# Kernel optimization log

Hardware: AMD Instinct MI355X
Metric: run time of the kernel (lower is better)

## Reference

```python
import math, functools
import jax, jax.numpy as jnp
from jax import lax

D_MODEL = 2048
BATCH = 1
SEQ = 8192
DEPTH = 1
DEC_BATCH = 128
DEC_SEQ = 1

D_MIX = D_MODEL
D_RNN = D_MIX // 2
N_RNN_BLOCKS = 16
RNN_BLOCK = D_RNN // N_RNN_BLOCKS
RNN_CONV = 4
LRU_C = 8.0
N_HEADS = 8
HEAD_DIM = 128
N_KV = 2
GROUP = N_HEADS // N_KV
D_ATTN = N_HEADS * HEAD_DIM
WINDOW = 128
BLOCK = 128
NUM_BUCKETS = 32
MAX_DISTANCE = 128
D_FF = 3 * D_MODEL
FFN_CONV = 3
N_META = 16
EPS = 1e-6
NEG = -1e30
D_IN = 2 * D_RNN + D_ATTN + 2 * N_KV * HEAD_DIM


def rmsnorm(x, g):
    xf = x.astype(jnp.float32)
    y = xf * lax.rsqrt(jnp.mean(xf * xf, axis=-1, keepdims=True) + EPS)
    return (y * g.astype(jnp.float32)).astype(x.dtype)


def causal_dwconv(x_hist, w, b):
    width = w.shape[0]
    t = x_hist.shape[1] - width + 1
    out = b
    for j in range(width):
        out = out + x_hist[:, j:j + t] * w[j]
    return out


def _lin_comb(left, right):
    a1, b1 = left
    a2, b2 = right
    return a1 * a2, a2 * b1 + b2


def rglru(xc, h0, gate_a_w, gate_a_b, gate_x_w, gate_x_b, rnn_lambda):
    bsz, t, _ = xc.shape
    xb = xc.reshape(bsz, t, N_RNN_BLOCKS, RNN_BLOCK)
    r = jax.nn.sigmoid((jnp.einsum('btnc,ncd->btnd', xb, gate_a_w).reshape(bsz, t, D_RNN) + gate_a_b).astype(jnp.float32))
    i = jax.nn.sigmoid((jnp.einsum('btnc,ncd->btnd', xb, gate_x_w).reshape(bsz, t, D_RNN) + gate_x_b).astype(jnp.float32))
    log_a = -LRU_C * r * jax.nn.softplus(-rnn_lambda.astype(jnp.float32))
    a = jnp.exp(log_a)
    b = jnp.sqrt(-jnp.expm1(2.0 * log_a)) * i * xc.astype(jnp.float32)
    a_cum, b_cum = lax.associative_scan(_lin_comb, (a, b), axis=1)
    h = a_cum * h0.astype(jnp.float32)[:, None] + b_cum
    return h.astype(xc.dtype), h[:, -1].astype(xc.dtype)


def rel_bucket(d):
    d = jnp.maximum(d, 0)
    exact = NUM_BUCKETS // 2
    large = exact + (jnp.log(jnp.maximum(d, 1).astype(jnp.float32) / exact)
                     / math.log(MAX_DISTANCE / exact) * (NUM_BUCKETS - exact)).astype(jnp.int32)
    large = jnp.minimum(large, NUM_BUCKETS - 1)
    return jnp.where(d < exact, d, large)


def rel_bias(d, table):
    q, s = d.shape
    bias = table[rel_bucket(d)].astype(jnp.float32)
    return bias.reshape(q, s, N_KV, GROUP).transpose(2, 3, 0, 1)


def sink_softmax(logits, sinks):
    sink = jnp.broadcast_to(sinks.astype(jnp.float32).reshape(N_KV, GROUP, 1, 1), logits.shape[:-1] + (1,))
    p = jax.nn.softmax(jnp.concatenate([logits, sink], axis=-1), axis=-1)
    return p[..., :-1]


def window_attn_prompt(q, k, v, sinks, table):
    bsz, t = q.shape[:2]
    p_front = (-N_META) % BLOCK
    p_end = (-(t + p_front)) % BLOCK
    pad = ((0, 0), (p_front, p_end), (0, 0), (0, 0))
    qp, kp, vp = jnp.pad(q, pad), jnp.pad(k, pad), jnp.pad(v, pad)
    tp = t + p_front + p_end
    nb = tp // BLOCK
    qb = qp.reshape(bsz, nb, BLOCK, N_KV, GROUP, HEAD_DIM)
    kb = kp.reshape(bsz, nb, BLOCK, N_KV, HEAD_DIM)
    vb = vp.reshape(bsz, nb, BLOCK, N_KV, HEAD_DIM)
    shift = ((0, 0), (1, 0), (0, 0), (0, 0), (0, 0))
    kk = jnp.concatenate([jnp.pad(kb, shift)[:, :-1], kb], axis=2)
    vv = jnp.concatenate([jnp.pad(vb, shift)[:, :-1], vb], axis=2)
    qi = jnp.arange(BLOCK)
    sj = jnp.arange(2 * BLOCK)
    d = BLOCK + qi[:, None] - sj[None, :]
    band = (d >= 0) & (d < WINDOW)
    kidx = jnp.arange(nb)[:, None] * BLOCK - BLOCK + sj[None, :]
    mask = band[None] & (kidx >= p_front)[:, None, :]
    logits = jnp.einsum('bnqkgd,bnskd->bnkgqs', qb, kk).astype(jnp.float32) * (HEAD_DIM ** -0.5)
    logits = logits + rel_bias(d, table)
    logits = jnp.where(mask[None, :, None, None], logits, NEG)
    p = sink_softmax(logits, sinks)
    out = jnp.einsum('bnkgqs,bnskd->bnqkgd', p.astype(v.dtype), vv).reshape(bsz, tp, D_ATTN)
    return out[:, p_front:p_front + t], k[:, -WINDOW:], v[:, -WINDOW:]


def window_attn_sample(q, k, v, k_buf, v_buf, sinks, table):
    bsz, s = q.shape[:2]
    kk = jnp.concatenate([k_buf, k], axis=1)
    vv = jnp.concatenate([v_buf, v], axis=1)
    d = (WINDOW + jnp.arange(s))[:, None] - jnp.arange(WINDOW + s)[None, :]
    mask = (d >= 0) & (d < WINDOW)
    qg = q.reshape(bsz, s, N_KV, GROUP, HEAD_DIM)
    logits = jnp.einsum('bqkgd,bskd->bkgqs', qg, kk).astype(jnp.float32) * (HEAD_DIM ** -0.5)
    logits = logits + rel_bias(d, table)
    logits = jnp.where(mask, logits, NEG)
    p = sink_softmax(logits, sinks)
    out = jnp.einsum('bkgqs,bskd->bqkgd', p.astype(v.dtype), vv).reshape(bsz, s, D_ATTN)
    return out, kk[:, -WINDOW:], vv[:, -WINDOW:]


def decoder_layer(x, rnn_conv_hist, rnn_h0, ffn_hist, attn_fn,
                  norm_mix, w_in, rnn_conv_w, rnn_conv_b, gate_a_w, gate_a_b, gate_x_w, gate_x_b,
                  rnn_lambda, norm_rnn_out, norm_attn_out, w_out,
                  norm_ffn, w_up, w_gate, ffn_conv_w, ffn_conv_b, w_down):
    bsz, t, _ = x.shape
    h = rmsnorm(x, norm_mix)
    z = h @ w_in
    o1 = D_RNN
    o2 = o1 + D_RNN
    o3 = o2 + D_ATTN
    o4 = o3 + N_KV * HEAD_DIM
    xr, gr, q, k, v = z[..., :o1], z[..., o1:o2], z[..., o2:o3], z[..., o3:o4], z[..., o4:]
    xr_hist = jnp.concatenate([rnn_conv_hist, xr], axis=1)
    xc = causal_dwconv(xr_hist, rnn_conv_w, rnn_conv_b)
    y_rnn, h_last = rglru(xc, rnn_h0, gate_a_w, gate_a_b, gate_x_w, gate_x_b, rnn_lambda)
    y_rnn = y_rnn * jax.nn.gelu(gr)
    y_attn, k_state, v_state = attn_fn(q.reshape(bsz, t, N_HEADS, HEAD_DIM),
                                       k.reshape(bsz, t, N_KV, HEAD_DIM),
                                       v.reshape(bsz, t, N_KV, HEAD_DIM))
    mix = jnp.concatenate([rmsnorm(y_rnn, norm_rnn_out), rmsnorm(y_attn, norm_attn_out)], axis=-1)
    x = x + mix @ w_out
    h2 = rmsnorm(x, norm_ffn)
    u = h2 @ w_up
    u_hist = jnp.concatenate([ffn_hist, u], axis=1)
    uc = causal_dwconv(u_hist, ffn_conv_w, ffn_conv_b)
    x = x + (jax.nn.gelu(uc) * (h2 @ w_gate)) @ w_down
    return x, xr_hist[:, -(RNN_CONV - 1):], h_last, k_state, v_state, u_hist[:, -(FFN_CONV - 1):]


def setup_inputs(seed: int = 0) -> dict:
    key = jax.random.key(seed)
    ks = jax.random.split(key, 32)
    f32 = jnp.float32
    nrm = lambda k, shape, s: jax.random.normal(k, shape, f32) * s
    u = jax.random.uniform(ks[10], (DEPTH, D_RNN), f32, 0.9, 0.999)
    s_gate = u ** (1.0 / LRU_C)
    rnn_lambda = jnp.log(s_gate) - jnp.log1p(-s_gate)
    return {
        "x_prompt": nrm(ks[0], (BATCH, SEQ, D_MODEL), 1.0),
        "x_sample": nrm(ks[1], (DEC_BATCH, DEC_SEQ, D_MODEL), 1.0),
        "state_rnn_conv": nrm(ks[2], (DEPTH, DEC_BATCH, RNN_CONV - 1, D_RNN), 1.0),
        "state_rnn_h": nrm(ks[3], (DEPTH, DEC_BATCH, D_RNN), 0.5),
        "cache_k_win": nrm(ks[4], (DEPTH, DEC_BATCH, WINDOW, N_KV, HEAD_DIM), 1.0),
        "cache_v_win": nrm(ks[5], (DEPTH, DEC_BATCH, WINDOW, N_KV, HEAD_DIM), 1.0),
        "state_ffn_conv": nrm(ks[6], (DEPTH, DEC_BATCH, FFN_CONV - 1, D_FF), 1.0),
        "meta_tokens": nrm(ks[7], (N_META, D_MODEL), 1.0),
        "rel_bias_table": nrm(ks[8], (NUM_BUCKETS, N_HEADS), 0.5),
        "norm_mix": 1.0 + nrm(ks[9], (DEPTH, D_MODEL), 0.02),
        "w_in": nrm(ks[11], (DEPTH, D_MODEL, D_IN), D_MODEL ** -0.5),
        "rnn_conv_w": nrm(ks[12], (DEPTH, RNN_CONV, D_RNN), RNN_CONV ** -0.5),
        "rnn_conv_b": nrm(ks[13], (DEPTH, D_RNN), 0.01),
        "gate_a_w": nrm(ks[14], (DEPTH, N_RNN_BLOCKS, RNN_BLOCK, RNN_BLOCK), RNN_BLOCK ** -0.5),
        "gate_a_b": nrm(ks[15], (DEPTH, D_RNN), 0.01),
        "gate_x_w": nrm(ks[16], (DEPTH, N_RNN_BLOCKS, RNN_BLOCK, RNN_BLOCK), RNN_BLOCK ** -0.5),
        "gate_x_b": nrm(ks[17], (DEPTH, D_RNN), 0.01),
        "rnn_lambda": rnn_lambda,
        "attn_sinks": nrm(ks[18], (DEPTH, N_HEADS), 0.5),
        "norm_rnn_out": 1.0 + nrm(ks[19], (DEPTH, D_RNN), 0.02),
        "norm_attn_out": 1.0 + nrm(ks[20], (DEPTH, D_ATTN), 0.02),
        "w_out": nrm(ks[21], (DEPTH, D_MIX, D_MODEL), D_MIX ** -0.5),
        "norm_ffn": 1.0 + nrm(ks[22], (DEPTH, D_MODEL), 0.02),
        "w_up": nrm(ks[23], (DEPTH, D_MODEL, D_FF), D_MODEL ** -0.5),
        "w_gate": nrm(ks[24], (DEPTH, D_MODEL, D_FF), D_MODEL ** -0.5),
        "ffn_conv_w": nrm(ks[25], (DEPTH, FFN_CONV, D_FF), FFN_CONV ** -0.5),
        "ffn_conv_b": nrm(ks[26], (DEPTH, D_FF), 0.01),
        "w_down": nrm(ks[27], (DEPTH, D_FF, D_MODEL), D_FF ** -0.5),
        "norm_final": 1.0 + nrm(ks[28], (D_MODEL,), 0.02),
    }


def reference(x_prompt, x_sample, state_rnn_conv, state_rnn_h, cache_k_win, cache_v_win, state_ffn_conv,
              meta_tokens, rel_bias_table, norm_mix, w_in, rnn_conv_w, rnn_conv_b,
              gate_a_w, gate_a_b, gate_x_w, gate_x_b, rnn_lambda, attn_sinks,
              norm_rnn_out, norm_attn_out, w_out, norm_ffn, w_up, w_gate,
              ffn_conv_w, ffn_conv_b, w_down, norm_final):
    dt = x_prompt.dtype
    meta = jnp.broadcast_to(meta_tokens.astype(dt)[None], (x_prompt.shape[0], N_META, D_MODEL))
    xp = jnp.concatenate([meta, x_prompt], axis=1)
    xs = x_sample
    bp = xp.shape[0]
    p_states = ([], [], [], [], [])
    s_states = ([], [], [], [], [])
    for l in range(DEPTH):
        lw = (norm_mix[l], w_in[l], rnn_conv_w[l], rnn_conv_b[l], gate_a_w[l], gate_a_b[l],
              gate_x_w[l], gate_x_b[l], rnn_lambda[l], norm_rnn_out[l], norm_attn_out[l], w_out[l],
              norm_ffn[l], w_up[l], w_gate[l], ffn_conv_w[l], ffn_conv_b[l], w_down[l])
        attn_p = functools.partial(window_attn_prompt, sinks=attn_sinks[l], table=rel_bias_table)
        xp, *ps = decoder_layer(xp,
                                jnp.zeros((bp, RNN_CONV - 1, D_RNN), dt),
                                jnp.zeros((bp, D_RNN), dt),
                                jnp.zeros((bp, FFN_CONV - 1, D_FF), dt),
                                attn_p, *lw)
        attn_s = functools.partial(window_attn_sample, k_buf=cache_k_win[l], v_buf=cache_v_win[l],
                                   sinks=attn_sinks[l], table=rel_bias_table)
        xs, *ss = decoder_layer(xs, state_rnn_conv[l], state_rnn_h[l], state_ffn_conv[l], attn_s, *lw)
        for lst, val in zip(p_states, ps):
            lst.append(val)
        for lst, val in zip(s_states, ss):
            lst.append(val)
    y_prompt = rmsnorm(xp, norm_final)[:, N_META:]
    y_sample = rmsnorm(xs, norm_final)
    return (y_prompt, y_sample,
            jnp.stack(p_states[0]), jnp.stack(p_states[1]), jnp.stack(p_states[2]),
            jnp.stack(p_states[3]), jnp.stack(p_states[4]),
            jnp.stack(s_states[0]), jnp.stack(s_states[1]), jnp.stack(s_states[2]),
            jnp.stack(s_states[3]), jnp.stack(s_states[4]))
```

## Files before the change

### kernel.hip

```cpp
#include <hip/hip_runtime.h>
#include <hip/hip_cooperative_groups.h>
#include <cstdio>
#include <cstdint>
#include <cstring>

constexpr int D = 2048, NBIG = 8192, NMETA = 16, NSAMP = 128, TP = NBIG + NMETA  ;
constexpr int MROWS = NBIG + NMETA + NSAMP  , MP = 8448  ;
constexpr int DRNN = 1024, DATT = 1024, DIN = 3584, DFF = 6144, HD = 128, NH = 8, NKV = 2, WIN = 128;
constexpr int ZC_XR = 0, ZC_GR = 1024, ZC_Q = 2048, ZC_K = 3072, ZC_V = 3328;
constexpr int ROW_META = NBIG, ROW_SAMP = NBIG + NMETA;
constexpr float EPS = 1e-6f;
__host__ __device__ __forceinline__ int tok2row(int t) { return t >= NMETA ? t - NMETA : ROW_META + t; }

constexpr size_t O_Y = 0, O_YS = 16777216, O_PRC = 17039360, O_PRH = 17042432, O_PK = 17043456, O_PV = 17076224, O_PFC = 17108992,
                 O_SRC = 17121280, O_SRH = 17514496, O_SK = 17645568, O_SV = 21839872, O_SFC = 26034176, O_END = 27607040;

typedef unsigned short bf16_t;
typedef float f32x4 __attribute__((ext_vector_type(4)));
typedef float f32x2 __attribute__((ext_vector_type(2)));
typedef unsigned u32x4 __attribute__((ext_vector_type(4)));
typedef unsigned u32x2 __attribute__((ext_vector_type(2)));

__device__ __forceinline__ float bf2f(bf16_t b) { return __uint_as_float(((unsigned)b) << 16); }
__device__ __forceinline__ unsigned f2bf(float f) { unsigned u = __float_as_uint(f); return (u + 0x7fffu + ((u >> 16) & 1u)) >> 16; }
__device__ __forceinline__ unsigned pk2(float lo, float hi) { return f2bf(lo) | (f2bf(hi) << 16); }
template <int XM> __device__ __forceinline__ float swz_xor(float v) {
    return __int_as_float(__builtin_amdgcn_ds_swizzle(__float_as_int(v), (XM << 10) | 0x1f)); }
__device__ __forceinline__ float sum_x32(float v) { auto r = __builtin_amdgcn_permlane32_swap(__float_as_uint(v), __float_as_uint(v), false, false); return __uint_as_float(r[0]) + __uint_as_float(r[1]); }
__device__ __forceinline__ float max_x32(float v) { auto r = __builtin_amdgcn_permlane32_swap(__float_as_uint(v), __float_as_uint(v), false, false); return fmaxf(__uint_as_float(r[0]), __uint_as_float(r[1])); }
__device__ __forceinline__ float wave_sum(float v) {
    v += swz_xor<1>(v); v += swz_xor<2>(v); v += swz_xor<4>(v); v += swz_xor<8>(v); v += swz_xor<16>(v);
    return sum_x32(v);
}
__device__ __forceinline__ float wave_max(float v) {
    v = fmaxf(v, swz_xor<1>(v)); v = fmaxf(v, swz_xor<2>(v)); v = fmaxf(v, swz_xor<4>(v)); v = fmaxf(v, swz_xor<8>(v)); v = fmaxf(v, swz_xor<16>(v));
    return max_x32(v);
}
__device__ __forceinline__ float gelu_tanh(float x) {
    const float e = __builtin_amdgcn_exp2f(x * (1.0f + 0.044715f * x * x) * (-2.3022081985f));
    return x * __builtin_amdgcn_rcpf(1.0f + e);
}
__device__ __forceinline__ float sigmoid_f(float x) { return __builtin_amdgcn_rcpf(1.0f + __builtin_amdgcn_exp2f(x * (-1.4426950409f))); }

struct RowMap { float* out; float* xs; };
__device__ __forceinline__ float* xrow_ptr(const RowMap& R, int row) {
    if (row < NBIG) return R.out + O_Y + (size_t)row * D;
    if (row < ROW_SAMP) return R.xs + (size_t)(row - ROW_META) * D;
    if (row < MROWS) return R.out + O_YS + (size_t)(row - ROW_SAMP) * D;
    return nullptr;
}
struct XIn { const float* xp; const float* meta; const float* xsamp; };
__device__ __forceinline__ const float* xin_ptr(const XIn& X, int row) {
    if (row < NBIG) return X.xp + (size_t)row * D;
    if (row < ROW_SAMP) return X.meta + (size_t)(row - ROW_META) * D;
    if (row < MROWS) return X.xsamp + (size_t)(row - ROW_SAMP) * D;
    return nullptr;
}
namespace pg8 {
#define PG8_LAS __attribute__((address_space(3)))
typedef unsigned short bf16_t;
typedef short bf16x8 __attribute__((ext_vector_type(8)));
typedef float f32x4 __attribute__((ext_vector_type(4)));
typedef unsigned u32x4 __attribute__((ext_vector_type(4)));
constexpr int BM = 256, BK = 64, HALF = 128, HTB = HALF * BK * 2  , STAGE_BYTES = 8 * HTB, NXCD = 8, WGM = 8;

__host__ __device__ __forceinline__ int lds_byte(int r, int c) { const int st = (r >> 4) * 2 + (c >> 5), rr = r & 15, cc = c & 31, ob = rr * 64 + cc * 2; return st * 1024 + (ob ^ (((ob >> 9) & 1) << 5)); }
__host__ __device__ __forceinline__ void stage_rc(int b, int& R, int& C) { const int st = b / 1024, sb = b % 1024, swz = sb ^ (((sb >> 9) & 1) << 5); R = (st >> 1) * 16 + swz / 64; C = (st & 1) * 32 + (swz % 64) / 2; }
__host__ __device__ __forceinline__ int perm32(int rho) { const int n = rho >> 4, i = rho & 15; return 8 * (i >> 2) + 4 * n + (i & 3); }

struct Unit { int pm, pn; };
struct Gemm { const bf16_t* A; const bf16_t* Bt; int M, N, K; };

struct StaticOrder {
    int nM, nN, nwg, G, c;
    __host__ __device__ void init(int M, int N, int G_, int c_) { nM = M / BM; nN = N / BM; nwg = nM * nN; G = G_; c = c_; }
    __host__ __device__ bool next(int i, Unit& u) const {
        const long L = (long)i * G + c; if (L >= nwg) return false;
        int wgid = (int)L; { const int q = nwg / NXCD, r = nwg % NXCD, xcd = wgid % NXCD, off = wgid / NXCD; wgid = (xcd < r ? xcd * (q + 1) : r * (q + 1) + (xcd - r) * q) + off; }
        const int nig = WGM * nN, gid = wgid / nig, fm = gid * WGM, gsz = (nM - fm) < WGM ? (nM - fm) : WGM;
        u.pm = fm + ((wgid % nig) % gsz); u.pn = (wgid % nig) / gsz; return true;
    }
    __device__ __forceinline__ void a_ready(const Unit&) const {}
    __device__ __forceinline__ void done(const Unit&) const {}
};

__device__ __forceinline__ unsigned cvt_pk_bf16(float lo, float hi) { unsigned r; asm volatile("v_cvt_pk_bf16_f32 %0, %1, %2" : "=v"(r) : "v"(lo), "v"(hi)); return r; }

struct EpiZ {
    static constexpr bool PERM = true, AFTER_DRAIN = false, MIDK = false;
    bf16_t* O; int ldc;
    __device__ __forceinline__ void operator()(const f32x4 (&acc)[2][2][4][2], const Unit& u, int wr, int wc, int fr, int fq) const {
        const int row0 = u.pm * BM + wr * 64 + fr, col0 = u.pn * BM + wc * 32 + 8 * fq;
#pragma unroll
        for (int ai = 0; ai < 2; ++ai)
#pragma unroll
            for (int m = 0; m < 4; ++m) { bf16_t* rowp = O + (size_t)(row0 + ai * HALF + m * 16) * ldc + col0;
#pragma unroll
                for (int bj = 0; bj < 2; ++bj) { const f32x4 v0 = acc[ai][bj][m][0], v1 = acc[ai][bj][m][1];
                    u32x4 w; w.x = cvt_pk_bf16(v0[0], v0[1]); w.y = cvt_pk_bf16(v0[2], v0[3]); w.z = cvt_pk_bf16(v1[0], v1[1]); w.w = cvt_pk_bf16(v1[2], v1[3]);
                    *(u32x4*)(rowp + bj * HALF) = w; } }
    }
};

struct EpiRes {
    static constexpr bool PERM = false, AFTER_DRAIN = false, MIDK = false;
    RowMap R; XIn X; int mode; int pad_;
    __device__ __forceinline__ void operator()(const f32x4 (&acc)[2][2][4][2], const Unit& u, int wr, int wc, int fr, int fq) const {
        const int col0 = u.pn * BM + wc * 32 + 4 * fq;
#pragma unroll
        for (int ai = 0; ai < 2; ++ai)
#pragma unroll
            for (int m = 0; m < 4; ++m) {
                const int row = u.pm * BM + ai * HALF + wr * 64 + m * 16 + fr;
                float* d = xrow_ptr(R, row);
                if (d) {
                    const float* b = mode == 0 ? xin_ptr(X, row) : d;
#pragma unroll
                    for (int bj = 0; bj < 2; ++bj)
#pragma unroll
                        for (int n = 0; n < 2; ++n) { const int off = col0 + bj * HALF + n * 16; *(f32x4*)(d + off) = *(const f32x4*)(b + off) + acc[ai][bj][m][n]; }
                }
            }
    }
};


struct EpiOut {
    static constexpr bool PERM = false, AFTER_DRAIN = false, MIDK = true;
    RowMap R; XIn X; bf16_t* X1b; const float* ssa; float* ss1;
    __device__ __forceinline__ void mid(f32x4 (&acc)[2][2][4][2], const Unit& u, int wr, int wc, int fr, int fq) const {
#pragma unroll
        for (int ai = 0; ai < 2; ++ai)
#pragma unroll
            for (int m = 0; m < 4; ++m) {
                const int row = u.pm * BM + ai * HALF + wr * 64 + m * 16 + fr;
                const float f = row < MROWS ? 1.0f / sqrtf(ssa[row] * (1.0f / DATT) + EPS) : 0.f;
#pragma unroll
                for (int bj = 0; bj < 2; ++bj)
#pragma unroll
                    for (int n = 0; n < 2; ++n) acc[ai][bj][m][n] *= f;
            }
    }
    __device__ __forceinline__ void operator()(const f32x4 (&acc)[2][2][4][2], const Unit& u, int wr, int wc, int fr, int fq) const {
        const int col0 = u.pn * BM + wc * 32 + 4 * fq;
#pragma unroll
        for (int ai = 0; ai < 2; ++ai)
#pragma unroll
            for (int m = 0; m < 4; ++m) {
                const int row = u.pm * BM + ai * HALF + wr * 64 + m * 16 + fr;
                float* d = xrow_ptr(R, row);
                if (d) {
                    const float* b = xin_ptr(X, row);
                    bf16_t* xb = X1b + (size_t)row * D;
                    float ss = 0.f;
#pragma unroll
                    for (int bj = 0; bj < 2; ++bj)
#pragma unroll
                        for (int n = 0; n < 2; ++n) { const int off = col0 + bj * HALF + n * 16; const f32x4 v = *(const f32x4*)(b + off) + acc[ai][bj][m][n];
                            *(f32x4*)(d + off) = v; *(u32x2*)(xb + off) = (u32x2){cvt_pk_bf16(v[0], v[1]), cvt_pk_bf16(v[2], v[3])};
                            ss += (v[0] * v[0] + v[1] * v[1]) + (v[2] * v[2] + v[3] * v[3]); }
                    ss += swz_xor<16>(ss); ss = sum_x32(ss);
                    if (fq == 0) atomicAdd(ss1 + row, ss);
                }
            }
    }
};

struct EpiUG {
    static constexpr bool PERM = true, AFTER_DRAIN = false, MIDK = false;
    unsigned char* ws; size_t o_act, o_ss1, o_halo, o_first; const float* cw; const float* cb; const float* st; float* out_sfc;
    __device__ __forceinline__ void operator()(const f32x4 (&acc)[2][2][4][2], const Unit& u, int wr, int wc, int fr, int fq) const {
        bf16_t* ACT = (bf16_t*)(ws + o_act); const float* rs1 = (const float*)(ws + o_ss1); float* halo = (float*)(ws + o_halo); float* first = (float*)(ws + o_first);
        const int lane = (fq << 4) | fr;
        const int ch0 = u.pn * 128 + wc * 32 + 8 * fq;
        float w0[8], w1[8], w2[8], b0[8];
#pragma unroll
        for (int h = 0; h < 2; ++h) {
            const f32x4 a = *(const f32x4*)(cw + ch0 + 4 * h), b = *(const f32x4*)(cw + DFF + ch0 + 4 * h), c = *(const f32x4*)(cw + 2 * DFF + ch0 + 4 * h), d = *(const f32x4*)(cb + ch0 + 4 * h);
#pragma unroll
            for (int j = 0; j < 4; ++j) { w0[4 * h + j] = a[j]; w1[4 * h + j] = b[j]; w2[4 * h + j] = c[j]; b0[4 * h + j] = d[j]; }
        }
        const int src1 = (lane & 48) | ((fr + 15) & 15), src2 = (lane & 48) | ((fr + 14) & 15);
#pragma unroll
        for (int ai = 0; ai < 2; ++ai) {
            float pu[8];
#pragma unroll
            for (int e = 0; e < 8; ++e) pu[e] = 0.f;
#pragma unroll
            for (int m = 0; m < 4; ++m) {
                const int R0 = u.pm * BM + ai * HALF + wr * 64 + m * 16, row = R0 + fr;
                if (R0 >= MROWS) continue;
                const float rs = 1.0f / sqrtf(rs1[row] * (1.0f / D) + EPS);
                float uu[8], gg[8];
#pragma unroll
                for (int n = 0; n < 2; ++n)
#pragma unroll
                    for (int j = 0; j < 4; ++j) { uu[4 * n + j] = acc[ai][0][m][n][j] * rs; gg[4 * n + j] = acc[ai][1][m][n][j] * rs; }
                if (R0 < NBIG) {
                    float act[8];
#pragma unroll
                    for (int e = 0; e < 8; ++e) {
                        const float c1 = __shfl(uu[e], src1), c2 = __shfl(uu[e], src2), p1 = __shfl(pu[e], src1), p2 = __shfl(pu[e], src2);
                        const float um1 = fr >= 1 ? c1 : p1, um2 = fr >= 2 ? c2 : p2;
                        act[e] = gelu_tanh(b0[e] + w0[e] * um2 + w1[e] * um1 + w2[e] * uu[e]) * gg[e];
                    }
                    const int q = R0 >> 6;
                    if (m == 0 && fr < 2) {
                        float* f = first + ((size_t)(q * 2 + fr) * 2) * DFF + ch0;
                        *(f32x4*)(f) = (f32x4){uu[0], uu[1], uu[2], uu[3]}; *(f32x4*)(f + 4) = (f32x4){uu[4], uu[5], uu[6], uu[7]};
                        *(f32x4*)(f + DFF) = (f32x4){gg[0], gg[1], gg[2], gg[3]}; *(f32x4*)(f + DFF + 4) = (f32x4){gg[4], gg[5], gg[6], gg[7]};
                    } else {
                        u32x4 w; w.x = cvt_pk_bf16(act[0], act[1]); w.y = cvt_pk_bf16(act[2], act[3]); w.z = cvt_pk_bf16(act[4], act[5]); w.w = cvt_pk_bf16(act[6], act[7]);
                        *(u32x4*)(ACT + (size_t)row * DFF + ch0) = w;
                    }
                    if (m == 3 && fr >= 14) {
                        float* f = halo + ((size_t)q * 2 + (fr - 14)) * DFF + ch0;
                        *(f32x4*)(f) = (f32x4){uu[0], uu[1], uu[2], uu[3]}; *(f32x4*)(f + 4) = (f32x4){uu[4], uu[5], uu[6], uu[7]};
                    }
#pragma unroll
                    for (int e = 0; e < 8; ++e) pu[e] = uu[e];
                } else if (R0 == ROW_META) {
                    if (fr >= 14) {
                        float* f = halo + ((size_t)128 * 2 + (fr - 14)) * DFF + ch0;
                        *(f32x4*)(f) = (f32x4){uu[0], uu[1], uu[2], uu[3]}; *(f32x4*)(f + 4) = (f32x4){uu[4], uu[5], uu[6], uu[7]};
                    }
                } else {
                    const int b = row - ROW_SAMP;
                    const float* s0p = st + ((size_t)b * 2) * DFF + ch0; const float* s1p = s0p + DFF;
                    const f32x4 s0a = *(const f32x4*)s0p, s0b = *(const f32x4*)(s0p + 4), s1a = *(const f32x4*)s1p, s1b = *(const f32x4*)(s1p + 4);
// ... 596 lines not shown
    {
        const int w = tid >> 2, part = tid & 3, d0 = 32 * part;
        float kv[32];
        if (w < 127) {
            const f32x4* kp = (const f32x4*)(A.cache_k + (((size_t)b * WIN + w + 1) * NKV + kvh) * HD + d0);
#pragma unroll
            for (int e = 0; e < 8; ++e) { const f32x4 v = kp[e]; kv[4 * e] = v.x; kv[4 * e + 1] = v.y; kv[4 * e + 2] = v.z; kv[4 * e + 3] = v.w; }
        } else {
            const u32x4* kp = (const u32x4*)(A.Z + (size_t)row * DIN + ZC_K + kvh * HD + d0);
#pragma unroll
            for (int e = 0; e < 4; ++e) { const u32x4 q = kp[e]; kv[8 * e] = bflo(q.x); kv[8 * e + 1] = bfhi(q.x); kv[8 * e + 2] = bflo(q.y); kv[8 * e + 3] = bfhi(q.y);
                kv[8 * e + 4] = bflo(q.z); kv[8 * e + 5] = bfhi(q.z); kv[8 * e + 6] = bflo(q.w); kv[8 * e + 7] = bfhi(q.w); }
        }
        f32x4* ko = (f32x4*)(A.out + O_SK + (((size_t)b * WIN + w) * NKV + kvh) * HD + d0);
#pragma unroll
        for (int e = 0; e < 8; ++e) ko[e] = (f32x4){kv[4 * e], kv[4 * e + 1], kv[4 * e + 2], kv[4 * e + 3]};
        float dt[4] = {0.f, 0.f, 0.f, 0.f};
#pragma unroll
        for (int e = 0; e < 32; ++e) {
#pragma unroll
            for (int gg = 0; gg < 4; ++gg) dt[gg] += sq[gg * 128 + d0 + e] * kv[e];
        }
#pragma unroll
        for (int gg = 0; gg < 4; ++gg) { dt[gg] += swz_xor<1>(dt[gg]); dt[gg] += swz_xor<2>(dt[gg]); }
        const float mine = part == 0 ? dt[0] : part == 1 ? dt[1] : part == 2 ? dt[2] : dt[3];
        sl[part * 128 + w] = mine + A.table[rel_bucket(127 - w) * NH + 4 * kvh + part];
    }
    __syncthreads();
    if (wave < 4) {
        const float sink = A.sinks[4 * kvh + wave];
        const float l0 = sl[wave * 128 + lane], l1 = sl[wave * 128 + 64 + lane];
        const float mx = fmaxf(wave_max(fmaxf(l0, l1)), sink);
        const float e0 = __expf(l0 - mx), e1 = __expf(l1 - mx);
        const float inv = 1.0f / (wave_sum(e0 + e1) + __expf(sink - mx));
        sl[wave * 128 + lane] = e0 * inv; sl[wave * 128 + 64 + lane] = e1 * inv;
    }
    __syncthreads();
    {
        const int d = tid & 127, qt = tid >> 7;
        float acc[4] = {0.f, 0.f, 0.f, 0.f};
#pragma unroll 8
        for (int i = 0; i < 32; ++i) {
            const int w = 32 * qt + i;
            const float v = w < 127 ? A.cache_v[(((size_t)b * WIN + w + 1) * NKV + kvh) * HD + d] : bf2f(A.Z[(size_t)row * DIN + ZC_V + kvh * HD + d]);
            A.out[O_SV + (((size_t)b * WIN + w) * NKV + kvh) * HD + d] = v;
#pragma unroll
            for (int gg = 0; gg < 4; ++gg) acc[gg] += sl[gg * 128 + w] * v;
        }
#pragma unroll
        for (int gg = 0; gg < 4; ++gg) so[(qt * 4 + gg) * 128 + d] = acc[gg];
    }
    __syncthreads();
    { const int gg = tid >> 7, d = tid & 127;
      const float v = so[(0 * 4 + gg) * 128 + d] + so[(1 * 4 + gg) * 128 + d] + so[(2 * 4 + gg) * 128 + d] + so[(3 * 4 + gg) * 128 + d];
      A.MIX[(size_t)row * D + (4 * kvh + gg) * HD + d] = (bf16_t)f2bf(v);
      const float ss = wave_sum(v * v);
      if (lane == 0) atomicAdd(A.ssa + row, ss); }
    __syncthreads();
}

__device__ __forceinline__ void prompt_states(const bf16_t* Z, float* out, int tid) {
    for (int e = tid; e < 32768; e += 512) {
        const int d = e & 127, kvh = (e >> 7) & 1, wi = e >> 8;
        const bf16_t* z = Z + (size_t)tok2row(TP - WIN + wi) * DIN + kvh * HD + d;
        out[O_PK + e] = bf2f(z[ZC_K]); out[O_PV + e] = bf2f(z[ZC_V]);
    }
    for (int e = tid; e < 3072; e += 512) { const int c = e & 1023, j = e >> 10; out[O_PRC + e] = bf2f(Z[(size_t)tok2row(TP - 3 + j) * DIN + ZC_XR + c]); }
}
__device__ __forceinline__ void fixup_elem(bf16_t* ACT, const float* halo, const float* first, const float* cw, const float* cb, float* out, int i) {
    if (i < 128 * 2 * DFF) {
        const int ch = i % DFF, rr = (i / DFF) & 1, q = i / (2 * DFF);
        const int qp = q == 0 ? 128 : q - 1;
        const float h0 = halo[((size_t)qp * 2 + 0) * DFF + ch], h1 = halo[((size_t)qp * 2 + 1) * DFF + ch];
        const float u0 = first[((size_t)(q * 2 + 0) * 2 + 0) * DFF + ch], u1 = first[((size_t)(q * 2 + 1) * 2 + 0) * DFF + ch];
        const float g = first[((size_t)(q * 2 + rr) * 2 + 1) * DFF + ch];
        const float um2 = rr == 0 ? h0 : h1, um1 = rr == 0 ? h1 : u0, uc = rr == 0 ? u0 : u1;
        const float a = gelu_tanh(cb[ch] + cw[ch] * um2 + cw[DFF + ch] * um1 + cw[2 * DFF + ch] * uc) * g;
        ACT[(size_t)(q * 64 + rr) * DFF + ch] = (bf16_t)f2bf(a);
    } else if (i < 128 * 2 * DFF + 2 * DFF) {
        const int e = i - 128 * 2 * DFF;
        out[O_PFC + e] = halo[(size_t)127 * 2 * DFF + e];
    }
}

typedef __attribute__((address_space(1))) unsigned gu32;
#define XB_TMO      128
#define XB_XCNT(j)  (256  + 64 * (j))
#define XB_XSUB(j)  (1280 + 64 * (j))
#define XB_XGEN(j)  (2304 + 64 * (j))
#define XB_TOP      3328
#define XB_TOPGEN   3392
#define XCD_BAR_WORDS 3456
#define XB_SPIN_CAP (1u << 18)

__device__ __forceinline__ unsigned xb_ld(unsigned* p)              { return __hip_atomic_load(p, __ATOMIC_RELAXED, __HIP_MEMORY_SCOPE_AGENT); }
__device__ __forceinline__ unsigned xb_add(unsigned* p, unsigned v) { return __hip_atomic_fetch_add(p, v, __ATOMIC_RELAXED, __HIP_MEMORY_SCOPE_AGENT); }
__device__ __forceinline__ unsigned xb_xcc_id() { return (unsigned)__builtin_amdgcn_s_getreg((3 << 11) | 20) & 0xFu; }
#define XB_SPIN(cond, bar) do { unsigned _sp = 0; while (cond) { __builtin_amdgcn_s_sleep(1); \
    if ((++_sp & 255u) == 0u) { if (xb_ld(&(bar)[XB_TMO])) break; if (_sp > XB_SPIN_CAP) { atomicAdd(&(bar)[XB_TMO], 1u); break; } } } } while (0)

struct XcdBarrier {
    unsigned* bar; unsigned x;
    volatile LAS unsigned* st;
};

__device__ __forceinline__ XcdBarrier xcd_barrier_post(unsigned* bar, volatile LAS unsigned* st) {
    XcdBarrier b; b.bar = bar; b.x = xb_xcc_id(); b.st = st;
    if (threadIdx.x == 0) (void)xb_add(&bar[XB_XCNT(b.x)], 1u);
    return b;
}
__device__ __forceinline__ void xcd_barrier_complete(unsigned* bar, unsigned x, unsigned& nloc, unsigned& nx) {
    const unsigned G = gridDim.x * gridDim.y * gridDim.z;
    unsigned sum, cnt, mine, sp = 0u;
    for (;;) {
        sum = 0u; cnt = 0u; mine = 0u;
#pragma unroll
        for (unsigned j = 0; j < 16; ++j) { const unsigned c = xb_ld(&bar[XB_XCNT(j)]); sum += c; cnt += (c > 0u) ? 1u : 0u; mine = (j == x) ? c : mine; }
        if (sum == G) break;
        __builtin_amdgcn_s_sleep(1);
        if ((++sp & 255u) == 0u) { if (xb_ld(&bar[XB_TMO])) break; if (sp > XB_SPIN_CAP) { atomicAdd(&bar[XB_TMO], 1u); break; } }
    }
    nloc = mine > 0u ? mine : 1u; nx = cnt > 0u ? cnt : 1u;
}

__device__ __forceinline__ void xcd_barrier(const XcdBarrier& b, bool leader) {
    asm volatile("s_waitcnt vmcnt(0)" ::: "memory");
    __syncthreads();
    if (leader) {
        unsigned* bar = b.bar;
        __builtin_amdgcn_s_waitcnt(0);
        unsigned nloc = b.st[0], nx = b.st[1];
        if (nloc == 0u) { xcd_barrier_complete(bar, b.x, nloc, nx); b.st[0] = nloc; b.st[1] = nx; }
        const unsigned old = xb_add(&bar[XB_XSUB(b.x)], 1u);
        const unsigned gen = old / nloc;
        if (old + 1u == (gen + 1u) * nloc) {
            __builtin_amdgcn_fence(__ATOMIC_RELEASE, "agent");
            asm volatile("s_waitcnt vmcnt(0)" ::: "memory");
            const unsigned og = xb_add(&bar[XB_TOP], 1u);
            const unsigned tg = og / nx;
            if (og + 1u == (tg + 1u) * nx) xb_add(&bar[XB_TOPGEN], 1u);
            else XB_SPIN(xb_ld(&bar[XB_TOPGEN]) == tg, bar);
            __builtin_amdgcn_fence(__ATOMIC_ACQUIRE, "agent");
            xb_add(&bar[XB_XGEN(b.x)], 1u);
            asm volatile("s_waitcnt vmcnt(0)" ::: "memory");
        } else {
            XB_SPIN(xb_ld(&bar[XB_XGEN(b.x)]) == gen, bar);
            __builtin_amdgcn_fence(__ATOMIC_ACQUIRE, "agent");
            asm volatile("s_waitcnt vmcnt(0)" ::: "memory");
        }
    }
    __syncthreads();
}

constexpr int LDS_BYTES = 147456;
constexpr int MISC_OFF = LDS_BYTES - 256;
static_assert(pg8::STAGE_BYTES <= LDS_BYTES && AT_LDS <= LDS_BYTES, "LDS map");
typedef const __attribute__((address_space(4))) Params* KParams;
__device__ __forceinline__ KParams kparams() { KParams q = (KParams)__builtin_amdgcn_kernarg_segment_ptr(); asm volatile("" : "+s"(q)); return q; }
#define PHASE_BEGIN() \
    KParams p = kparams(); \
    int wave = wave_s; asm volatile("" : "+s"(wave)); const int lane = fresh_lane(); const int tid = wave * 64 + lane; (void)tid; \
    unsigned char* ws = p->ws; float* out = p->out; (void)out; \
    bf16_t *Wt_in = (bf16_t*)(ws + WS_WIN), *Wt_out = (bf16_t*)(ws + WS_WOUT), *Wt_ug = (bf16_t*)(ws + WS_WUG), *Wt_dn = (bf16_t*)(ws + WS_WDN); (void)Wt_in; (void)Wt_out; (void)Wt_ug; (void)Wt_dn; \
    bf16_t *H0 = (bf16_t*)(ws + WS_H0), *Z = (bf16_t*)(ws + WS_Z), *MIX = (bf16_t*)(ws + WS_MIX), *ACT = (bf16_t*)(ws + WS_ACT), *X1b = (bf16_t*)(ws + WS_X1B); (void)H0; (void)Z; (void)MIX; (void)ACT; (void)X1b; \
    float *XS = (float*)(ws + WS_XS), *ssa = (float*)(ws + WS_SSA), *ss1 = (float*)(ws + WS_RS1), *halo = (float*)(ws + WS_HALO), *first = (float*)(ws + WS_FIRST); (void)ssa; (void)ss1; (void)halo; (void)first; \
    XIn X; X.xp = p->x_prompt; X.meta = p->meta; X.xsamp = p->x_sample; (void)X; \
    RowMap R; R.out = out; R.xs = XS; (void)R
#define SCAN_IN() ScanIn SI; SI.Z = Z; SI.R = R; SI.MIX = MIX; SI.st_conv = p->st_conv; SI.st_h = p->st_h; SI.conv_w = p->conv_w; SI.conv_b = p->conv_b; SI.ga_b = p->ga_b; SI.gx_b = p->gx_b; SI.lam = p->lam; \
    SI.gwf = (const u32x4*)(ws + WS_GWF); SI.sumA = (float*)(ws + WS_SUMA); SI.sumB = (float*)(ws + WS_SUMB); SI.sumHA = (float*)(ws + WS_SUMHA); SI.sumHB = (float*)(ws + WS_SUMHB); \
    SI.oma = (bf16_t*)(out + O_Y); SI.bb = SI.oma + (size_t)MP * DRNN; SI.out = out

__global__ void __launch_bounds__(512, 2) mega(Params p_unused) {
    extern __shared__ __attribute__((aligned(16))) unsigned char lds_raw[];
    LAS unsigned char* lds = (LAS unsigned char*)lds_raw;
    cg::grid_group grid = cg::this_grid();
    const int bid = blockIdx.x, G = gridDim.x;
    const int wave_s = __builtin_amdgcn_readfirstlane(threadIdx.x >> 6);
    volatile LAS unsigned* MISC = (volatile LAS unsigned*)(lds + MISC_OFF);
    if (threadIdx.x < 64) MISC[threadIdx.x] = 0u;
    __syncthreads();
    XcdBarrier bar;
    { KParams p = kparams(); bar = xcd_barrier_post((unsigned*)(p->ws + WS_CTL), MISC + 8); }

    {
        PHASE_BEGIN();
        WPrep W; W.w_in = p->w_in; W.w_out = p->w_out; W.w_up = p->w_up; W.w_gate = p->w_gate; W.w_down = p->w_down; W.g_mix = p->norm_mix; W.g_rnn = p->norm_rnn; W.g_attn = p->norm_attn; W.g_ffn = p->norm_ffn;
        W.t_in = Wt_in; W.t_out = Wt_out; W.t_ug = Wt_ug; W.t_dn = Wt_dn;
        const int half = tid >> 8;
        LAS float* s = (LAS float*)(lds + half * 16896);
        {
            const int t256 = tid & 255;
            int it = 2 * bid + half;
            f32x4 cur[4];
            WTile tc = wprep_decode(W, it < WT_TOTAL ? it : 0);
            if (it < WT_TOTAL) wprep_load(tc, t256, cur);
            while (it < WT_TOTAL) {
                const int nx = it + 2 * G;
                f32x4 nxt[4];
                const WTile tn = wprep_decode(W, nx < WT_TOTAL ? nx : it);
                wprep_load(tn, t256, nxt);
                wprep_store(W, tc, t256, cur, s);
#pragma unroll
                for (int i = 0; i < 4; ++i) cur[i] = nxt[i];
                tc = tn; it = nx;
            }
        }
        for (int i = bid * 512 + tid; i < 16384; i += G * 512) prep_gwf_frag(p->ga_w, p->gx_w, (u32x4*)(ws + WS_GWF), i);
        for (int row = bid * 8 + wave; row < MP; row += G * 8) prep_row(X, H0, row, lane);
        for (int i = bid * 512 + tid; i < 2 * MP; i += G * 512) ssa[i] = 0.f;
    }
    grid.sync();
    {
        PHASE_BEGIN();
        Gemm g; g.A = H0; g.Bt = Wt_in; g.M = MP; g.N = DIN; g.K = D;
        pg8::StaticOrder S; S.init(MP, DIN, G, bid);
        pg8::EpiZ E; E.O = Z; E.ldc = DIN;
        pg8::gemm_phase<pg8::EpiZ, pg8::StaticOrder, true, true>(lds, g, S, E, tid);
    }
    xcd_barrier(bar, wave_s == 0 && fresh_lane() == 0);
    {
        PHASE_BEGIN();
        SCAN_IN();
        AttnIn A; A.Z = Z; A.MIX = MIX; A.ssa = ssa; A.cache_k = p->cache_k; A.cache_v = p->cache_v; A.sinks = p->sinks; A.table = p->table; A.out = out;
        for (int it = bid; it < 2 * N_QB; it += G) attn_prompt_unit(A, lds, it & 1, it >> 1, tid);
        for (int it = bid; it < 2 * NSAMP; it += G) attn_sample_item(A, lds, it >> 1, it & 1, tid);
        for (int it = (bid + G - (120 % G)) % G; it < 4; it += G) rglru_sample_out(SI, lds, it, wave, lane);
        for (int it = G - 1 - bid; it < 2 * NCHUNK; it += G) rglru_passA(SI, (2 * NCHUNK - 1 - it) >> 1, (2 * NCHUNK - 1 - it) & 1, wave, lane);
        if (bid == (G > 2 ? 2 : 0)) prompt_states(Z, out, tid);
    }
    xcd_barrier(bar, wave_s == 0 && fresh_lane() == 0);
    {
        PHASE_BEGIN();
        SCAN_IN();
        for (int it = bid; it < 129; it += G) rglru_passB(SI, lds, 128 - it, wave, lane);
    }
    xcd_barrier(bar, wave_s == 0 && fresh_lane() == 0);
    {
        PHASE_BEGIN();
        Gemm g; g.A = MIX; g.Bt = Wt_out; g.M = MP; g.N = D; g.K = D;
        pg8::StaticOrder S; S.init(MP, D, G, bid);
        pg8::EpiOut E; E.R = R; E.X = X; E.X1b = X1b; E.ssa = ssa; E.ss1 = ss1;
        pg8::gemm_phase<pg8::EpiOut, pg8::StaticOrder, true, true>(lds, g, S, E, tid);
    }
    xcd_barrier(bar, wave_s == 0 && fresh_lane() == 0);
    {
        PHASE_BEGIN();
        Gemm g; g.A = X1b; g.Bt = Wt_ug; g.M = MP; g.N = 2 * DFF; g.K = D;
        pg8::StaticOrder S; S.init(MP, 2 * DFF, G, bid);
        pg8::EpiUG E; E.ws = ws; E.o_act = WS_ACT; E.o_ss1 = WS_RS1; E.o_halo = WS_HALO; E.o_first = WS_FIRST; E.cw = p->fconv_w; E.cb = p->fconv_b; E.st = p->st_ffn; E.out_sfc = out + O_SFC;
        pg8::gemm_phase<pg8::EpiUG, pg8::StaticOrder, true, true>(lds, g, S, E, tid);
    }
    xcd_barrier(bar, wave_s == 0 && fresh_lane() == 0);
    {
        PHASE_BEGIN();
        Gemm g; g.A = ACT; g.Bt = Wt_dn; g.M = MP; g.N = D; g.K = DFF;
        pg8::StaticOrder S; S.init(MP, D, G, bid);
        pg8::Unit u;
        for (int i = 0; S.next(i, u); ++i)
            if (u.pm < NBIG / 256)
                for (int e = tid; e < 8 * DFF; e += 512) fixup_elem(ACT, halo, first, p->fconv_w, p->fconv_b, out, (8 * u.pm) * DFF + e);
        if (bid == 0) for (int e = tid; e < 2 * DFF; e += 512) fixup_elem(ACT, halo, first, p->fconv_w, p->fconv_b, out, 128 * 2 * DFF + e);
        asm volatile("s_waitcnt vmcnt(0)" ::: "memory");
        __syncthreads();
        pg8::EpiRes E; E.R = R; E.X = X; E.mode = 1; E.pad_ = 0;
        pg8::gemm_phase<pg8::EpiRes, pg8::StaticOrder, true, true>(lds, g, S, E, tid);
    }
    xcd_barrier(bar, wave_s == 0 && fresh_lane() == 0);
    {
        PHASE_BEGIN();
        for (int r = bid * 8 + wave; r < NBIG + NSAMP; r += G * 8) final_row(out, p->norm_final, r, lane);
    }
}

extern "C" void kernel_launch(void* const* d_in, const int* in_sizes, int n_in, void* d_out, int out_size, void* d_ws, size_t ws_size, hipStream_t stream) {
    static int grid = 0;
    if (ws_size < WS_END) return;
    if (grid == 0) {
        if (n_in != 29 || out_size != (int)O_END || ws_size < WS_END) fprintf(stderr, "kernel_launch: unexpected shapes n_in %d out %d ws %zu (need %zu)\n", n_in, out_size, ws_size, (size_t)WS_END);
        int dev = 0, cus = 0, per_cu = 0;
        (void)hipGetDevice(&dev);
        (void)hipDeviceGetAttribute(&cus, hipDeviceAttributeMultiprocessorCount, dev);
        (void)hipFuncSetAttribute((const void*)mega, hipFuncAttributeMaxDynamicSharedMemorySize, LDS_BYTES);
        (void)hipOccupancyMaxActiveBlocksPerMultiprocessor(&per_cu, (const void*)mega, 512, LDS_BYTES);
        if (per_cu < 1) { fprintf(stderr, "kernel_launch: occupancy query says %d blocks per CU\n", per_cu); per_cu = 1; }
        grid = cus * per_cu;
        if (grid <= 0) grid = 256;
    }
    Params p; memset(&p, 0, sizeof p);
    const float* const* in = (const float* const*)d_in;
    p.x_prompt = in[0]; p.x_sample = in[1]; p.st_conv = in[2]; p.st_h = in[3]; p.cache_k = in[4]; p.cache_v = in[5]; p.st_ffn = in[6]; p.meta = in[7]; p.table = in[8];
    p.norm_mix = in[9]; p.w_in = in[10]; p.conv_w = in[11]; p.conv_b = in[12]; p.ga_w = in[13]; p.ga_b = in[14]; p.gx_w = in[15]; p.gx_b = in[16]; p.lam = in[17]; p.sinks = in[18];
    p.norm_rnn = in[19]; p.norm_attn = in[20]; p.w_out = in[21]; p.norm_ffn = in[22]; p.w_up = in[23]; p.w_gate = in[24]; p.fconv_w = in[25]; p.fconv_b = in[26]; p.w_down = in[27]; p.norm_final = in[28];
    p.out = (float*)d_out; p.ws = (unsigned char*)d_ws;
    (void)hipMemsetAsync((unsigned char*)d_ws + WS_CTL, 0, 16384, stream);
    void* args[] = {&p};
    hipError_t e = hipLaunchCooperativeKernel((const void*)mega, dim3(grid), dim3(512), args, LDS_BYTES, stream);
    if (e != hipSuccess) fprintf(stderr, "kernel_launch: cooperative launch failed: %s (grid %d)\n", hipGetErrorString(e), grid);
}
```

Baseline: 1.321 ms.

## Handle meta+sample tail rows of late GEMMs with dedicated skinny MFMA kernels

The output, up/gate and down projection GEMMs now tile only the 8192 prompt rows. The 144 meta and sample rows, which previously needed a whole padded 256-row M tile, go through a new skinny path: each block computes a 16-column slice with a split-K across waves and an LDS reduction, then applies the same epilogues (residual, norm sums, conv+GELU, atomic residual add). This removes wasted MFMA work on the padded tail tile, at the cost of atomics and extra per-block passes after the main GEMM. The first grid.sync is also replaced with the custom XCD barrier.

```diff
diff --git a/kernel.hip b/kernel.hip
--- a/kernel.hip
+++ b/kernel.hip
@@ -73,8 +73,8 @@
 
 struct StaticOrder {
     int nM, nN, nwg, G, c;
-    __host__ __device__ void init(int M, int N, int G_, int c_) { nM = M / BM; nN = N / BM; nwg = nM * nN; G = G_; c = c_; }
-    __host__ __device__ bool next(int i, Unit& u) const {
+    __host__ __device__ __forceinline__ void init(int M, int N, int G_, int c_) { nM = M / BM; nN = N / BM; nwg = nM * nN; G = G_; c = c_; }
+    __host__ __device__ __forceinline__ bool next(int i, Unit& u) const {
         const long L = (long)i * G + c; if (L >= nwg) return false;
         int wgid = (int)L; { const int q = nwg / NXCD, r = nwg % NXCD, xcd = wgid % NXCD, off = wgid / NXCD; wgid = (xcd < r ? xcd * (q + 1) : r * (q + 1) + (xcd - r) * q) + off; }
         const int nig = WGM * nN, gid = wgid / nig, fm = gid * WGM, gsz = (nM - fm) < WGM ? (nM - fm) : WGM;
@@ -977,6 +977,117 @@
     __syncthreads();
 }
 
+
+constexpr int SK_ROWS = 144, SK_RB = 9;
+template <int CB, class Scale>
+__device__ __forceinline__ void skinny_accum(LAS float* tile, const bf16_t* A, int lda, const bf16_t* Wt, int ldw, const int (&wrow)[CB], int k0, int KL, int tid, int wave, int lane, Scale scale) {
+    const int wsel = (wave + (int)blockIdx.x) & 7;
+    const int fr = lane & 15, fq = lane >> 4, kw = k0 + wsel * (KL >> 3) + 8 * fq, nks = KL >> 8;
+    const int ksrot = ((int)blockIdx.x >> 3) % nks;
+    f32x4 acc[SK_RB][CB];
+#pragma unroll
+    for (int rb = 0; rb < SK_RB; ++rb)
+#pragma unroll
+        for (int cb = 0; cb < CB; ++cb) acc[rb][cb] = (f32x4){0.f, 0.f, 0.f, 0.f};
+    const bf16_t* ap = A + (size_t)(ROW_META + fr) * lda + kw;
+    const bf16_t* bp[CB];
+#pragma unroll
+    for (int cb = 0; cb < CB; ++cb) bp[cb] = Wt + (size_t)(wrow[cb] + fr) * ldw + kw;
+#pragma unroll 2
+    for (int ks0 = 0; ks0 < nks; ++ks0) {
+        const int ks = ks0 + ksrot < nks ? ks0 + ksrot : ks0 + ksrot - nks;
+        bf16x8 af[SK_RB], bf[CB];
+#pragma unroll
+        for (int rb = 0; rb < SK_RB; ++rb) af[rb] = __builtin_bit_cast(bf16x8, *(const u32x4*)(ap + (size_t)(16 * rb) * lda + 32 * ks));
+#pragma unroll
+        for (int cb = 0; cb < CB; ++cb) bf[cb] = __builtin_bit_cast(bf16x8, *(const u32x4*)(bp[cb] + 32 * ks));
+#pragma unroll
+        for (int rb = 0; rb < SK_RB; ++rb)
+#pragma unroll
+            for (int cb = 0; cb < CB; ++cb) acc[rb][cb] = __builtin_amdgcn_mfma_f32_16x16x32_bf16(af[rb], bf[cb], acc[rb][cb], 0, 0, 0);
+    }
+#pragma unroll
+    for (int rb = 0; rb < SK_RB; ++rb)
+#pragma unroll
+        for (int j = 0; j < 4; ++j) {
+            const float s = scale(wsel, 16 * rb + 4 * fq + j);
+#pragma unroll
+            for (int cb = 0; cb < CB; ++cb) acc[rb][cb][j] *= s;
+        }
+    LAS f32x4* slab = (LAS f32x4*)tile;
+    constexpr int SLAB = SK_RB * CB * 64;
+#pragma unroll
+    for (int half = 4; half >= 1; half >>= 1) {
+        if (wave >= half && wave < 2 * half) {
+#pragma unroll
+            for (int rb = 0; rb < SK_RB; ++rb)
+#pragma unroll
+                for (int cb = 0; cb < CB; ++cb) slab[(wave - half) * SLAB + (rb * CB + cb) * 64 + lane] = acc[rb][cb];
+        }
+        __syncthreads();
+        if (wave < half) {
+#pragma unroll
+            for (int rb = 0; rb < SK_RB; ++rb)
+#pragma unroll
+                for (int cb = 0; cb < CB; ++cb) acc[rb][cb] += slab[wave * SLAB + (rb * CB + cb) * 64 + lane];
+        }
+        __syncthreads();
+    }
+    if (wave == 0) {
+#pragma unroll
+        for (int rb = 0; rb < SK_RB; ++rb)
+#pragma unroll
+            for (int cb = 0; cb < CB; ++cb) slab[(rb * CB + cb) * 64 + lane] = acc[rb][cb];
+    }
+    __syncthreads();
+}
+template <int CB> __device__ __forceinline__ float sk_at(const LAS float* tile, int r, int cb, int c) { return tile[((((r >> 4) * CB + cb) * 64) + ((r & 15) >> 2) * 16 + c) * 4 + (r & 3)]; }
+__device__ __forceinline__ void skinny_out(LAS unsigned char* lds, const bf16_t* MIX, const bf16_t* Wt_out, const RowMap& R, const XIn& X, bf16_t* X1b, const float* ssa, float* ss1, int cg, int tid, int wave, int lane) {
+    LAS float* tile = (LAS float*)lds;
+    const int wrow[1] = {16 * cg};
+    skinny_accum<1>(tile, MIX, D, Wt_out, D, wrow, 0, D, tid, wave, lane, [&](int w, int r) { return w < 4 ? 1.0f / sqrtf(ssa[ROW_META + r] * (1.0f / DATT) + EPS) : 1.0f; });
+    for (int e = tid; e < SK_ROWS * 16; e += 512) {
+        const int r = e >> 4, c = e & 15, row = ROW_META + r, col = 16 * cg + c;
+        const float v = xin_ptr(X, row)[col] + sk_at<1>(tile, r, 0, c);
+        xrow_ptr(R, row)[col] = v;
+        X1b[(size_t)row * D + col] = (bf16_t)f2bf(v);
+        float ss = v * v;
+        ss += swz_xor<1>(ss); ss += swz_xor<2>(ss); ss += swz_xor<4>(ss); ss += swz_xor<8>(ss);
+        if (c == 0) atomicAdd(ss1 + row, ss);
+    }
+    __syncthreads();
+}
+__device__ __forceinline__ void skinny_ug(LAS unsigned char* lds, const bf16_t* X1b, const bf16_t* Wt_ug, bf16_t* ACT, const float* ss1, const float* cw, const float* cb, const float* st, float* halo, float* out_sfc,
+                                          int cgp, int tid, int wave, int lane) {
+    LAS float* tile = (LAS float*)lds;
+    const int ch0 = 16 * cgp;
+    const int wrow[2] = {256 * (ch0 >> 7) + (ch0 & 127), 256 * (ch0 >> 7) + 128 + (ch0 & 127)};
+    skinny_accum<2>(tile, X1b, D, Wt_ug, D, wrow, 0, D, tid, wave, lane, [](int, int) { return 1.0f; });
+    for (int e = tid; e < SK_ROWS * 16; e += 512) {
+        const int r = e >> 4, c = e & 15, row = ROW_META + r, ch = ch0 + c;
+        const float rs = 1.0f / sqrtf(ss1[row] * (1.0f / D) + EPS);
+        const float u = sk_at<2>(tile, r, 0, c) * rs, g = sk_at<2>(tile, r, 1, c) * rs;
+        if (r >= NMETA) {
+            const int b = r - NMETA;
+            const float s0 = st[((size_t)b * 2) * DFF + ch], s1 = st[((size_t)b * 2 + 1) * DFF + ch];
+            const float a = gelu_tanh(cb[ch] + cw[ch] * s0 + cw[DFF + ch] * s1 + cw[2 * DFF + ch] * u) * g;
+            ACT[(size_t)row * DFF + ch] = (bf16_t)f2bf(a);
+            out_sfc[((size_t)b * 2) * DFF + ch] = s1; out_sfc[((size_t)b * 2 + 1) * DFF + ch] = u;
+        } else if (r >= NMETA - 2) halo[((size_t)128 * 2 + (r - (NMETA - 2))) * DFF + ch] = u;
+    }
+    __syncthreads();
+}
+__device__ __forceinline__ void skinny_down(LAS unsigned char* lds, const bf16_t* ACT, const bf16_t* Wt_dn, const RowMap& R, int cg, int khalf, int tid, int wave, int lane) {
+    LAS float* tile = (LAS float*)lds;
+    const int wrow[1] = {16 * cg};
+    skinny_accum<1>(tile, ACT, DFF, Wt_dn, DFF, wrow, khalf * (DFF / 2), DFF / 2, tid, wave, lane, [](int, int) { return 1.0f; });
+    for (int e = tid; e < SK_ROWS * 16; e += 512) {
+        const int r = e >> 4, c = e & 15;
+        if (r >= NMETA) atomicAdd(xrow_ptr(R, ROW_META + r) + 16 * cg + c, sk_at<1>(tile, r, 0, c));
+    }
+    __syncthreads();
+}
+
 constexpr int LDS_BYTES = 147456;
 constexpr int MISC_OFF = LDS_BYTES - 256;
 static_assert(pg8::STAGE_BYTES <= LDS_BYTES && AT_LDS <= LDS_BYTES, "LDS map");
@@ -998,7 +1109,6 @@
 __global__ void __launch_bounds__(512, 2) mega(Params p_unused) {
     extern __shared__ __attribute__((aligned(16))) unsigned char lds_raw[];
     LAS unsigned char* lds = (LAS unsigned char*)lds_raw;
-    cg::grid_group grid = cg::this_grid();
     const int bid = blockIdx.x, G = gridDim.x;
     const int wave_s = __builtin_amdgcn_readfirstlane(threadIdx.x >> 6);
     volatile LAS unsigned* MISC = (volatile LAS unsigned*)(lds + MISC_OFF);
@@ -1034,7 +1144,7 @@
         for (int row = bid * 8 + wave; row < MP; row += G * 8) prep_row(X, H0, row, lane);
         for (int i = bid * 512 + tid; i < 2 * MP; i += G * 512) ssa[i] = 0.f;
     }
-    grid.sync();
+    xcd_barrier(bar, wave_s == 0 && fresh_lane() == 0);
     {
         PHASE_BEGIN();
         Gemm g; g.A = H0; g.Bt = Wt_in; g.M = MP; g.N = DIN; g.K = D;
@@ -1062,24 +1172,28 @@
     xcd_barrier(bar, wave_s == 0 && fresh_lane() == 0);
     {
         PHASE_BEGIN();
-        Gemm g; g.A = MIX; g.Bt = Wt_out; g.M = MP; g.N = D; g.K = D;
-        pg8::StaticOrder S; S.init(MP, D, G, bid);
+        Gemm g; g.A = MIX; g.Bt = Wt_out; g.M = NBIG; g.N = D; g.K = D;
+        pg8::StaticOrder S; S.init(NBIG, D, G, bid);
         pg8::EpiOut E; E.R = R; E.X = X; E.X1b = X1b; E.ssa = ssa; E.ss1 = ss1;
         pg8::gemm_phase<pg8::EpiOut, pg8::StaticOrder, true, true>(lds, g, S, E, tid);
+        { const int lane2 = fresh_lane(), tid2 = wave * 64 + lane2;
+          for (int it = bid; it < D / 16; it += G) skinny_out(lds, MIX, Wt_out, R, X, X1b, ssa, ss1, it, tid2, wave, lane2); }
     }
     xcd_barrier(bar, wave_s == 0 && fresh_lane() == 0);
     {
         PHASE_BEGIN();
-        Gemm g; g.A = X1b; g.Bt = Wt_ug; g.M = MP; g.N = 2 * DFF; g.K = D;
-        pg8::StaticOrder S; S.init(MP, 2 * DFF, G, bid);
+        Gemm g; g.A = X1b; g.Bt = Wt_ug; g.M = NBIG; g.N = 2 * DFF; g.K = D;
+        pg8::StaticOrder S; S.init(NBIG, 2 * DFF, G, bid);
         pg8::EpiUG E; E.ws = ws; E.o_act = WS_ACT; E.o_ss1 = WS_RS1; E.o_halo = WS_HALO; E.o_first = WS_FIRST; E.cw = p->fconv_w; E.cb = p->fconv_b; E.st = p->st_ffn; E.out_sfc = out + O_SFC;
         pg8::gemm_phase<pg8::EpiUG, pg8::StaticOrder, true, true>(lds, g, S, E, tid);
+        { const int lane2 = fresh_lane(), tid2 = wave * 64 + lane2;
+          for (int it = bid; it < DFF / 16; it += G) skinny_ug(lds, X1b, Wt_ug, ACT, ss1, p->fconv_w, p->fconv_b, p->st_ffn, halo, out + O_SFC, it, tid2, wave, lane2); }
     }
     xcd_barrier(bar, wave_s == 0 && fresh_lane() == 0);
     {
         PHASE_BEGIN();
-        Gemm g; g.A = ACT; g.Bt = Wt_dn; g.M = MP; g.N = D; g.K = DFF;
-        pg8::StaticOrder S; S.init(MP, D, G, bid);
+        Gemm g; g.A = ACT; g.Bt = Wt_dn; g.M = NBIG; g.N = D; g.K = DFF;
+        pg8::StaticOrder S; S.init(NBIG, D, G, bid);
         pg8::Unit u;
         for (int i = 0; S.next(i, u); ++i)
             if (u.pm < NBIG / 256)
@@ -1089,6 +1203,8 @@
         __syncthreads();
         pg8::EpiRes E; E.R = R; E.X = X; E.mode = 1; E.pad_ = 0;
         pg8::gemm_phase<pg8::EpiRes, pg8::StaticOrder, true, true>(lds, g, S, E, tid);
+        { const int lane2 = fresh_lane(), tid2 = wave * 64 + lane2;
+          for (int it = bid; it < 2 * (D / 16); it += G) skinny_down(lds, ACT, Wt_dn, R, it >> 1, it & 1, tid2, wave, lane2); }
     }
     xcd_barrier(bar, wave_s == 0 && fresh_lane() == 0);
     {
```

New measurement: 1.161 ms. 12.1% less time.
